# Kernel optimization log

Measured on AMD Instinct MI355X. Metric: run time of the kernel, lower is better.

## Reference

```python
"""Hybrid decoder trunk: 4 layers of an interleaved + parallel hybrid with Hymba-style meta tokens.

Even layers: RG-LRU (Griffin) and chunked gated linear attention (GLA) run as parallel head
groups behind one combined input projection and one output projection. Odd layers: multi-head
latent attention (DeepSeek-V3 MLA) with a decoupled rotary key. Every branch is gated
Mamba-block style by a SiLU path of its own width. Pre-RMSNorm, plain residual adds, final RMSNorm.

Inputs : x (BATCH, SEQ, D_MODEL) float32, positions (BATCH, SEQ) int32, learned parameters.
Output : (BATCH, SEQ, D_MODEL); the 16 prepended meta tokens are dropped.
"""
import jax, jax.numpy as jnp
from jax import lax
import numpy as np

D_MODEL = 1024
BATCH = 8
SEQ = 2048
DEPTH = 4

N_META = 16
EPS = 1e-6
RNN_WIDTH = D_MODEL
RNN_BLOCKS = 8
RNN_BLOCK = RNN_WIDTH // RNN_BLOCKS
CONV_WIDTH = 4
RGLRU_C = 8.0
GLA_HEADS = 4
GLA_DK = D_MODEL // 2 // GLA_HEADS
GLA_DV = D_MODEL // GLA_HEADS
GLA_GATE_RANK = 16
GLA_TAU = 16.0
GLA_CHUNK = 64
MLA_HEADS = 16
MLA_NOPE = 64
MLA_ROPE = 32
MLA_V = 64
MLA_Q_RANK = D_MODEL // 2
MLA_KV_RANK = D_MODEL // 4
ROPE_BASE = 10000.0
Q_BLOCK = 128

N_AB = (DEPTH + 1) // 2
N_C = DEPTH // 2

EVEN_SPLITS = (RNN_WIDTH, RNN_WIDTH, GLA_HEADS * GLA_DK, GLA_HEADS * GLA_DK,
               GLA_HEADS * GLA_DV, GLA_GATE_RANK, GLA_HEADS * GLA_DV)
EVEN_IN = sum(EVEN_SPLITS)
EVEN_MIX = RNN_WIDTH + GLA_HEADS * GLA_DV
ODD_SPLITS = (MLA_Q_RANK, MLA_KV_RANK, MLA_ROPE, MLA_HEADS * MLA_V)
ODD_IN = sum(ODD_SPLITS)
ODD_MIX = MLA_HEADS * MLA_V


def _split(t, sizes):
    idx = np.cumsum(sizes)[:-1].tolist()
    return jnp.split(t, idx, axis=-1)


def rmsnorm(x, g):
    xf = x.astype(jnp.float32)
    y = xf * lax.rsqrt(jnp.mean(xf * xf, axis=-1, keepdims=True) + EPS)
    return (y * g.astype(jnp.float32)).astype(x.dtype)


def apply_rope(x, cos, sin):
    xf = x.astype(jnp.float32)
    x1, x2 = jnp.split(xf, 2, axis=-1)
    return jnp.concatenate([x1 * cos - x2 * sin, x2 * cos + x1 * sin], axis=-1).astype(x.dtype)


def causal_conv(x, w, b):
    T = x.shape[1]
    xp = jnp.pad(x, ((0, 0), (CONV_WIDTH - 1, 0), (0, 0)))
    y = xp[:, 0:T] * w[0]
    for k in range(1, CONV_WIDTH):
        y = y + xp[:, k:k + T] * w[k]
    return y + b


def rglru(x, gate_a_w, gate_a_b, gate_x_w, gate_x_b, lam):
    B, T, _ = x.shape
    xf = x.astype(jnp.float32)
    xb = xf.reshape(B, T, RNN_BLOCKS, RNN_BLOCK)
    r = jax.nn.sigmoid(jnp.einsum('btgi,gij->btgj', xb, gate_a_w.astype(jnp.float32)).reshape(B, T, RNN_WIDTH)
                       + gate_a_b.astype(jnp.float32))
    i = jax.nn.sigmoid(jnp.einsum('btgi,gij->btgj', xb, gate_x_w.astype(jnp.float32)).reshape(B, T, RNN_WIDTH)
                       + gate_x_b.astype(jnp.float32))
    log_a = -RGLRU_C * r * jax.nn.softplus(-lam.astype(jnp.float32))
    a = jnp.exp(log_a)
    u = jnp.sqrt(-jnp.expm1(2.0 * log_a)) * (i * xf)

    def combine(e1, e2):
        a1, b1 = e1
        a2, b2 = e2
        return a1 * a2, a2 * b1 + b2

    _, h = lax.associative_scan(combine, (a, u), axis=1)
    return h.astype(x.dtype)


def gla_chunked(q, k, v, log_alpha):
    B, T, H, DK = q.shape
    DV = v.shape[-1]
    dtype = v.dtype
    pad = (-N_META) % GLA_CHUNK
    padf = lambda t: jnp.pad(t.astype(jnp.float32), ((0, 0), (pad, 0), (0, 0), (0, 0)))
    q, k, v, la = padf(q), padf(k), padf(v), padf(log_alpha)
    Tp = T + pad
    N = Tp // GLA_CHUNK

    def chunks(t):
        return t.reshape(B, N, GLA_CHUNK, H, t.shape[-1]).transpose(1, 0, 3, 2, 4)

    q, k, v, la = chunks(q), chunks(k), chunks(v), chunks(la)
    b = jnp.cumsum(la, axis=3)
    b_last = b[:, :, :, -1:, :]
    q_dec = q * jnp.exp(b)
    k_inv = k * jnp.exp(-b)
    k_end = k * jnp.exp(b_last - b)
    causal = jnp.tril(jnp.ones((GLA_CHUNK, GLA_CHUNK), dtype=bool))
    s = jnp.where(causal, jnp.einsum('nbhcd,nbhsd->nbhcs', q_dec, k_inv), 0.0)
    o_intra = jnp.einsum('nbhcs,nbhse->nbhce', s, v)

    def step(S, inp):
        qd, ke, vv, bl = inp
        o = jnp.einsum('bhcd,bhde->bhce', qd, S)
        S = jnp.exp(bl)[:, :, 0, :, None] * S + jnp.einsum('bhcd,bhce->bhde', ke, vv)
        return S, o

    S0 = jnp.zeros((B, H, DK, DV), jnp.float32)
    _, o_inter = lax.scan(step, S0, (q_dec, k_end, v, b_last))
    o = (o_intra + o_inter).transpose(1, 0, 3, 2, 4).reshape(B, Tp, H, DV)[:, pad:]
    return o.astype(dtype)


def ab_mixer(h, w_in, conv_w, conv_b, gate_a_w, gate_a_b, gate_x_w, gate_x_b, lam,
             alpha_w, alpha_b, gla_norm, w_out):
    B, T, _ = h.shape
    xa, ga, q, k, v, ad, gb = _split(h @ w_in, EVEN_SPLITS)
    ya = rglru(causal_conv(xa, conv_w, conv_b), gate_a_w, gate_a_b, gate_x_w, gate_x_b, lam)
    ya = ya * jax.nn.silu(ga)
    q = q.reshape(B, T, GLA_HEADS, GLA_DK) * (GLA_DK ** -0.5)
    k = k.reshape(B, T, GLA_HEADS, GLA_DK)
    v = v.reshape(B, T, GLA_HEADS, GLA_DV)
    log_alpha = jax.nn.log_sigmoid((ad @ alpha_w + alpha_b).astype(jnp.float32)) / GLA_TAU
    log_alpha = log_alpha.reshape(B, T, GLA_HEADS, GLA_DK)
    ob = rmsnorm(gla_chunked(q, k, v, log_alpha), gla_norm).reshape(B, T, GLA_HEADS * GLA_DV)
    ob = ob * jax.nn.silu(gb)
    return jnp.concatenate([ya, ob], axis=-1) @ w_out


def causal_mla_attention(q_nope, q_rope, k_nope, k_rope, v):
    T = q_nope.shape[1]
    Tp = -(-T // Q_BLOCK) * Q_BLOCK
    padt = lambda t: jnp.pad(t, ((0, 0), (0, Tp - T)) + ((0, 0),) * (t.ndim - 2))
    q_nope, q_rope, k_nope, k_rope, v = map(padt, (q_nope, q_rope, k_nope, k_rope, v))
    scale = (MLA_NOPE + MLA_ROPE) ** -0.5
    outs = []
    for n in range(Tp // Q_BLOCK):
        q0, q1 = n * Q_BLOCK, (n + 1) * Q_BLOCK
        s = (jnp.einsum('bqhd,bkhd->bhqk', q_nope[:, q0:q1], k_nope[:, :q1])
             + jnp.einsum('bqhr,bkr->bhqk', q_rope[:, q0:q1], k_rope[:, :q1]))
        s = s.astype(jnp.float32) * scale
        qi = jnp.arange(q0, q1)[:, None]
        ki = jnp.arange(q1)[None, :]
        s = jnp.where(ki <= qi, s, -jnp.inf)
        p = jax.nn.softmax(s, axis=-1).astype(v.dtype)
        outs.append(jnp.einsum('bhqk,bkhd->bqhd', p, v[:, :q1]))
    return jnp.concatenate(outs, axis=1)[:, :T]


def mla_mixer(h, w_in, q_norm, w_q_up, kv_norm, w_kv_up, w_out, cos, sin):
    B, T, _ = h.shape
    cq, ckv, k_rope, gate = _split(h @ w_in, ODD_SPLITS)
    q = (rmsnorm(cq, q_norm) @ w_q_up).reshape(B, T, MLA_HEADS, MLA_NOPE + MLA_ROPE)
    q_nope, q_rope = q[..., :MLA_NOPE], q[..., MLA_NOPE:]
    kv = (rmsnorm(ckv, kv_norm) @ w_kv_up).reshape(B, T, MLA_HEADS, MLA_NOPE + MLA_V)
    k_nope, v = kv[..., :MLA_NOPE], kv[..., MLA_NOPE:]
    q_rope = apply_rope(q_rope, cos[:, :, None, :], sin[:, :, None, :])
    k_rope = apply_rope(k_rope, cos, sin)
    o = causal_mla_attention(q_nope, q_rope, k_nope, k_rope, v).reshape(B, T, ODD_MIX)
    return (o * jax.nn.silu(gate)) @ w_out


def setup_inputs(seed: int = 0) -> dict:
    key = jax.random.key(seed)
    ks = iter(jax.random.split(key, 32))
    nrm = lambda shape, scale: jax.random.normal(next(ks), shape, jnp.float32) * scale
    u = jax.random.uniform(next(ks), (N_AB, RNN_WIDTH), jnp.float32, 0.9, 0.999)
    s = u ** (1.0 / RGLRU_C)
    lam = jnp.log(s) - jnp.log1p(-s)
    return {
        "x": nrm((BATCH, SEQ, D_MODEL), 1.0),
        "positions": jnp.broadcast_to(jnp.arange(SEQ, dtype=jnp.int32)[None], (BATCH, SEQ)),
        "meta_tokens": nrm((N_META, D_MODEL), 1.0),
        "ab_norm": 1.0 + nrm((N_AB, D_MODEL), 0.1),
        "ab_w_in": nrm((N_AB, D_MODEL, EVEN_IN), D_MODEL ** -0.5),
        "ab_conv_w": nrm((N_AB, CONV_WIDTH, RNN_WIDTH), CONV_WIDTH ** -0.5),
        "ab_conv_b": nrm((N_AB, RNN_WIDTH), 0.01),
        "ab_gate_a_w": nrm((N_AB, RNN_BLOCKS, RNN_BLOCK, RNN_BLOCK), RNN_BLOCK ** -0.5),
        "ab_gate_a_b": nrm((N_AB, RNN_WIDTH), 0.01),
        "ab_gate_x_w": nrm((N_AB, RNN_BLOCKS, RNN_BLOCK, RNN_BLOCK), RNN_BLOCK ** -0.5),
        "ab_gate_x_b": nrm((N_AB, RNN_WIDTH), 0.01),
        "ab_lru_lambda": lam,
        "ab_alpha_w": nrm((N_AB, GLA_GATE_RANK, GLA_HEADS * GLA_DK), GLA_GATE_RANK ** -0.5),
        "ab_alpha_b": nrm((N_AB, GLA_HEADS * GLA_DK), 0.1),
        "ab_gla_norm": 1.0 + nrm((N_AB, GLA_DV), 0.1),
        "ab_w_out": nrm((N_AB, EVEN_MIX, D_MODEL), EVEN_MIX ** -0.5),
        "c_norm": 1.0 + nrm((N_C, D_MODEL), 0.1),
        "c_w_in": nrm((N_C, D_MODEL, ODD_IN), D_MODEL ** -0.5),
        "c_q_norm": 1.0 + nrm((N_C, MLA_Q_RANK), 0.1),
        "c_w_q_up": nrm((N_C, MLA_Q_RANK, MLA_HEADS * (MLA_NOPE + MLA_ROPE)), MLA_Q_RANK ** -0.5),
        "c_kv_norm": 1.0 + nrm((N_C, MLA_KV_RANK), 0.1),
        "c_w_kv_up": nrm((N_C, MLA_KV_RANK, MLA_HEADS * (MLA_NOPE + MLA_V)), MLA_KV_RANK ** -0.5),
        "c_w_out": nrm((N_C, ODD_MIX, D_MODEL), ODD_MIX ** -0.5),
        "final_norm": 1.0 + nrm((D_MODEL,), 0.1),
    }


def reference(x, positions, meta_tokens, ab_norm, ab_w_in, ab_conv_w, ab_conv_b, ab_gate_a_w,
              ab_gate_a_b, ab_gate_x_w, ab_gate_x_b, ab_lru_lambda, ab_alpha_w, ab_alpha_b,
              ab_gla_norm, ab_w_out, c_norm, c_w_in, c_q_norm, c_w_q_up, c_kv_norm, c_w_kv_up,
              c_w_out, final_norm):
    B = x.shape[0]
    meta = jnp.broadcast_to(meta_tokens.astype(x.dtype)[None], (B, N_META, D_MODEL))
    h = jnp.concatenate([meta, x], axis=1)
    meta_pos = jnp.broadcast_to(jnp.arange(N_META, dtype=positions.dtype)[None], (B, N_META))
    pos = jnp.concatenate([meta_pos, positions + N_META], axis=1)
    inv_freq = ROPE_BASE ** (-jnp.arange(0, MLA_ROPE, 2, dtype=jnp.float32) / MLA_ROPE)
    ang = pos.astype(jnp.float32)[..., None] * inv_freq
    cos, sin = jnp.cos(ang), jnp.sin(ang)
    for layer in range(DEPTH):
        j = layer // 2
        if layer % 2 == 0:
            h = h + ab_mixer(rmsnorm(h, ab_norm[j]), ab_w_in[j], ab_conv_w[j], ab_conv_b[j],
                             ab_gate_a_w[j], ab_gate_a_b[j], ab_gate_x_w[j], ab_gate_x_b[j],
                             ab_lru_lambda[j], ab_alpha_w[j], ab_alpha_b[j], ab_gla_norm[j],
                             ab_w_out[j])
        else:
            h = h + mla_mixer(rmsnorm(h, c_norm[j]), c_w_in[j], c_q_norm[j], c_w_q_up[j],
                              c_kv_norm[j], c_w_kv_up[j], c_w_out[j], cos, sin)
    h = rmsnorm(h, final_norm)
    return h[:, N_META:]
```

## Files before the change

### kernel.hip

```cpp
#include <hip/hip_runtime.h>
#include <hip/hip_cooperative_groups.h>
#include <cstdio>
#include <cmath>
namespace cg = cooperative_groups;

typedef unsigned short bf16_t;
typedef short bf16x8 __attribute__((ext_vector_type(8)));
typedef float f32x4 __attribute__((ext_vector_type(4)));
typedef unsigned u32x4 __attribute__((ext_vector_type(4)));
typedef unsigned u32x2 __attribute__((ext_vector_type(2)));

constexpr int T_ = 2064;
constexpr int M_ = 8 * T_;
constexpr int TP_ = 2112;
constexpr float EPS_ = 1e-6f;
constexpr int SMEM_BYTES = 75776;
constexpr float QSCALE_MLA = 0.10206207261596575f * 1.4426950408889634f;

constexpr size_t W_PER_J = 11796480;
constexpr size_t W_IN_E = 0, W_OUT_E = 5373952, W_IN_O = 7471104, W_Q = 9437184, W_KV = 10223616, W_O = 10747904;

struct Params {
  const float* x; const int* positions; const float* meta;
  const float *ab_norm, *ab_w_in, *ab_conv_w, *ab_conv_b, *ab_gate_a_w, *ab_gate_a_b, *ab_gate_x_w, *ab_gate_x_b,
      *ab_lam, *ab_alpha_w, *ab_alpha_b, *ab_gla_norm, *ab_w_out;
  const float *c_norm, *c_w_in, *c_q_norm, *c_w_q_up, *c_kv_norm, *c_w_kv_up, *c_w_out, *final_norm;
  float* out;
  unsigned char* ws;
  float inv_freq[16];
};

struct WS {
  bf16_t *HHI, *HLO; float2* ROPE;
  bf16_t *XA, *GA, *Q, *K, *V, *GB, *AD; float* SSQ; float* BL;
  bf16_t *CQ, *CKV, *GATE, *KR, *QB, *KN, *VT;
  bf16_t* W;
};

__device__ __forceinline__ unsigned char* opaque_ptr(unsigned char* q) {
  unsigned lo = (unsigned)(unsigned long long)q, hi = (unsigned)((unsigned long long)q >> 32);
  asm volatile("" : "+v"(lo), "+v"(hi));
  lo = __builtin_amdgcn_readfirstlane(lo); hi = __builtin_amdgcn_readfirstlane(hi);
  typedef __attribute__((address_space(1))) unsigned char gu8;
  return (unsigned char*)(gu8*)(((unsigned long long)hi << 32) | lo);
}
__device__ __forceinline__ WS make_ws(const Params& p) {
  WS w;
  unsigned char* b = opaque_ptr(p.ws);
  w.HHI = (bf16_t*)b; b += (size_t)M_ * 2048;
  w.HLO = (bf16_t*)b; b += (size_t)M_ * 2048;
  w.ROPE = (float2*)b; b += (size_t)M_ * 128;
  unsigned char* r = b;
  w.XA = (bf16_t*)r; r += (size_t)M_ * 2048;
  w.GA = (bf16_t*)r; r += (size_t)M_ * 2048;
  w.Q = (bf16_t*)r; r += (size_t)M_ * 1024;
  w.K = (bf16_t*)r; r += (size_t)M_ * 1024;
  w.V = (bf16_t*)r; r += (size_t)M_ * 2048;
  w.GB = (bf16_t*)r; r += (size_t)M_ * 2048;
  w.AD = (bf16_t*)r; r += (size_t)M_ * 32;
  w.SSQ = (float*)r; r += (size_t)M_ * 128;
  w.BL = (float*)r; r += (size_t)8 * 4 * 33 * 128 * 4;
  r = b;
  w.CQ = (bf16_t*)r; r += (size_t)M_ * 1024;
  w.CKV = (bf16_t*)r; r += (size_t)M_ * 512;
  w.GATE = (bf16_t*)r; r += (size_t)M_ * 2048;
  w.KR = (bf16_t*)r; r += (size_t)M_ * 64;
  w.QB = (bf16_t*)r; r += (size_t)M_ * 3072;
  w.KN = (bf16_t*)r; r += (size_t)M_ * 2048;
  w.VT = (bf16_t*)r; r += (size_t)128 * 64 * TP_ * 2;
  w.W = (bf16_t*)opaque_ptr((unsigned char*)p.out);
  return w;
}

__device__ __forceinline__ unsigned cvt_pk_bf16(float lo, float hi) {
  unsigned r; asm("v_cvt_pk_bf16_f32 %0, %1, %2" : "=v"(r) : "v"(lo), "v"(hi)); return r;
}
__device__ __forceinline__ float bf2f(bf16_t v) { return __uint_as_float(((unsigned)v) << 16); }
__device__ __forceinline__ float bflo(unsigned v) { return __uint_as_float(v << 16); }
__device__ __forceinline__ float bfhi(unsigned v) { return __uint_as_float(v & 0xffff0000u); }
__device__ __forceinline__ bf16_t f2bf(float f) { return (bf16_t)(cvt_pk_bf16(f, 0.f) & 0xffffu); }
__device__ __forceinline__ float sigmoidf_(float x) { return 1.f / (1.f + __expf(-x)); }
__device__ __forceinline__ float siluf_(float x) { return x / (1.f + __expf(-x)); }
__device__ __forceinline__ bf16x8 as_bf16x8(u32x4 v) { return __builtin_bit_cast(bf16x8, v); }
__device__ __forceinline__ int opaque_tid() { int t = threadIdx.x; asm volatile("" : "+v"(t)); return t; }
__device__ __forceinline__ int xcd_bid(int bid) { const int gpx = gridDim.x >> 3; return (bid & 7) * gpx + (bid >> 3); }
__device__ __forceinline__ int opaque_bid() { int t = blockIdx.x; asm volatile("" : "+s"(t)); return t; }
#define MFMA16(a, b, c) __builtin_amdgcn_mfma_f32_16x16x32_bf16((a), (b), (c), 0, 0, 0)

__shared__ __attribute__((aligned(16))) unsigned char smem[SMEM_BYTES + 16];

#define XB_TMO      128
#define XB_XCNT(j)  (256  + 64 * (j))
#define XB_XSUB(j)  (1280 + 64 * (j))
#define XB_XGEN(j)  (2304 + 64 * (j))
#define XB_TOP      3328
#define XB_TOPGEN   3392
#define XCD_BAR_WORDS 3456
#define XB_SPIN_CAP (1u << 18)
#define LAS __attribute__((address_space(3)))
constexpr size_t BAR_OFF = 260046848;

__device__ __forceinline__ unsigned xb_ld(unsigned* p)              { return __hip_atomic_load(p, __ATOMIC_RELAXED, __HIP_MEMORY_SCOPE_AGENT); }
__device__ __forceinline__ unsigned xb_add(unsigned* p, unsigned v) { return __hip_atomic_fetch_add(p, v, __ATOMIC_RELAXED, __HIP_MEMORY_SCOPE_AGENT); }
__device__ __forceinline__ unsigned xb_xcc_id() { return (unsigned)__builtin_amdgcn_s_getreg((3 << 11) | 20) & 0xFu; }
#define XB_SPIN(cond, bar) do { unsigned _sp = 0; while (cond) { __builtin_amdgcn_s_sleep(1); \
    if ((++_sp & 255u) == 0u) { if (xb_ld(&(bar)[XB_TMO])) break; if (_sp > XB_SPIN_CAP) { atomicAdd(&(bar)[XB_TMO], 1u); break; } } } } while (0)

struct XcdBarrier { unsigned* bar; unsigned x; volatile LAS unsigned* st; };

__device__ __forceinline__ XcdBarrier xcd_barrier_post(unsigned* bar, volatile LAS unsigned* st) {
    XcdBarrier b; b.bar = bar; b.x = xb_xcc_id(); b.st = st;
    if (threadIdx.x == 0) (void)xb_add(&bar[XB_XCNT(b.x)], 1u);
    return b;
}
__device__ __forceinline__ void xcd_barrier_complete(unsigned* bar, unsigned x, unsigned& nloc, unsigned& nx) {
    const unsigned G = gridDim.x * gridDim.y * gridDim.z;
    unsigned sum, cnt, mine, sp = 0u;
    for (;;) {
        sum = 0u; cnt = 0u; mine = 0u;
#pragma unroll
        for (unsigned j = 0; j < 16; ++j) { const unsigned c = xb_ld(&bar[XB_XCNT(j)]); sum += c; cnt += (c > 0u) ? 1u : 0u; mine = (j == x) ? c : mine; }
        if (sum == G) break;
        __builtin_amdgcn_s_sleep(1);
        if ((++sp & 255u) == 0u) { if (xb_ld(&bar[XB_TMO])) break; if (sp > XB_SPIN_CAP) { atomicAdd(&bar[XB_TMO], 1u); break; } }
    }
    nloc = mine > 0u ? mine : 1u; nx = cnt > 0u ? cnt : 1u;
}
__device__ __forceinline__ void xcd_barrier(const XcdBarrier& b) {
    asm volatile("s_waitcnt vmcnt(0)" ::: "memory");
    __syncthreads();
    if (threadIdx.x == 0) {
        unsigned* bar = b.bar;
        __builtin_amdgcn_s_waitcnt(0);
        unsigned nloc = b.st[0], nx = b.st[1];
        if (nloc == 0u) { xcd_barrier_complete(bar, b.x, nloc, nx); b.st[0] = nloc; b.st[1] = nx; }
        const unsigned old = xb_add(&bar[XB_XSUB(b.x)], 1u);
        const unsigned gen = old / nloc;
        if (old + 1u == (gen + 1u) * nloc) {
            __builtin_amdgcn_fence(__ATOMIC_RELEASE, "agent");
            asm volatile("s_waitcnt vmcnt(0)" ::: "memory");
            const unsigned og = xb_add(&bar[XB_TOP], 1u);
            const unsigned tg = og / nx;
            if (og + 1u == (tg + 1u) * nx) xb_add(&bar[XB_TOPGEN], 1u);
            else XB_SPIN(xb_ld(&bar[XB_TOPGEN]) == tg, bar);
            __builtin_amdgcn_fence(__ATOMIC_ACQUIRE, "agent");
            xb_add(&bar[XB_XGEN(b.x)], 1u);
            asm volatile("s_waitcnt vmcnt(0)" ::: "memory");
        } else {
            XB_SPIN(xb_ld(&bar[XB_XGEN(b.x)]) == gen, bar);
            __builtin_amdgcn_fence(__ATOMIC_ACQUIRE, "agent");
            asm volatile("s_waitcnt vmcnt(0)" ::: "memory");
        }
    }
    __syncthreads();
}


__device__ __forceinline__ int map_even_in(int n) { return n < 4096 ? n : (n < 5120 ? n + 16 : (n < 5136 ? n - 1024 : -1)); }
__device__ __forceinline__ int map_odd_in(int n) { return n < 768 ? n : (n < 1792 ? n + 32 : (n < 1824 ? n - 1024 : -1)); }

__device__ __forceinline__ void convert_tile(const float* __restrict__ src, int K, int Nsrc, bf16_t* __restrict__ dst,
                                             int kind, const float* __restrict__ g, int tile) {
  float* tl = (float*)smem;
  const int nkt = K >> 6;
  const int ntile = tile / nkt, ktile = tile - ntile * nkt;
  const int n0 = ntile * 64, k0 = ktile * 64;
  const int tid = opaque_tid();
  const int nl = tid & 63, kq = tid >> 6;
  const int n = n0 + nl;
  const int sc = kind == 0 ? map_even_in(n) : (kind == 1 ? map_odd_in(n) : n);
  float cs = 1.f;
  if (kind == 0 && n >= 2048 && n < 2560) cs = 0.08838834764831845f;
  if (kind == 2) cs = QSCALE_MLA;
#pragma unroll
  for (int i = 0; i < 16; ++i) {
    const int kl = kq + 4 * i;
    float v = 0.f;
    if (sc >= 0) {
      v = src[(size_t)(k0 + kl) * Nsrc + sc] * cs;
      if (g) v *= g[k0 + kl];
    }
    tl[kl * 65 + nl] = v;
  }
  __syncthreads();
#pragma unroll
  for (int i = 0; i < 2; ++i) {
    const int c = tid + 256 * i;
    const int nl2 = c >> 3, kc = c & 7;
    float v[8];
#pragma unroll
    for (int jj = 0; jj < 8; ++jj) v[jj] = tl[(kc * 8 + jj) * 65 + nl2];
    u32x4 pk;
    pk.x = cvt_pk_bf16(v[0], v[1]); pk.y = cvt_pk_bf16(v[2], v[3]); pk.z = cvt_pk_bf16(v[4], v[5]); pk.w = cvt_pk_bf16(v[6], v[7]);
    *(u32x4*)(dst + (size_t)(n0 + nl2) * K + k0 + kc * 8) = pk;
  }
  __syncthreads();
}

__device__ __forceinline__ void phase_prologue(const Params& p, const WS& ws) {
  for (int id = opaque_bid(); id < 5760; id += gridDim.x) {
    const int j = id / 2880; int r = id - j * 2880;
    bf16_t* wb = ws.W + (size_t)j * W_PER_J;
    if (r < 1312) convert_tile(p.ab_w_in + (size_t)j * 1024 * 5136, 1024, 5136, wb + W_IN_E, 0, p.ab_norm + j * 1024, r);
    else if ((r -= 1312) < 512) convert_tile(p.ab_w_out + (size_t)j * 2048 * 1024, 2048, 1024, wb + W_OUT_E, 3, nullptr, r);
    else if ((r -= 512) < 480) convert_tile(p.c_w_in + (size_t)j * 1024 * 1824, 1024, 1824, wb + W_IN_O, 1, p.c_norm + j * 1024, r);
    else if ((r -= 480) < 192) convert_tile(p.c_w_q_up + (size_t)j * 512 * 1536, 512, 1536, wb + W_Q, 2, p.c_q_norm + j * 512, r);
    else if ((r -= 192) < 128) convert_tile(p.c_w_kv_up + (size_t)j * 256 * 2048, 256, 2048, wb + W_KV, 3, p.c_kv_norm + j * 256, r);
    else { r -= 128; convert_tile(p.c_w_out + (size_t)j * 1024 * 1024, 1024, 1024, wb + W_O, 3, nullptr, r); }
  }
  const size_t gtid = (size_t)opaque_bid() * 256 + opaque_tid(), gsz = (size_t)gridDim.x * 256;
  for (size_t idx = gtid; idx < (size_t)M_ * 256; idx += gsz) {
    const int row = (int)(idx >> 8), c4 = (int)(idx & 255);
    const int b = row / T_, t = row - b * T_;
    const float* src = t < 16 ? p.meta + (size_t)t * 1024 : p.x + ((size_t)b * 2048 + (t - 16)) * 1024;
    const float4 v = *(const float4*)(src + c4 * 4);
    u32x2 hi; hi.x = cvt_pk_bf16(v.x, v.y); hi.y = cvt_pk_bf16(v.z, v.w);
    u32x2 lo; lo.x = cvt_pk_bf16(v.x - bflo(hi.x), v.y - bfhi(hi.x)); lo.y = cvt_pk_bf16(v.z - bflo(hi.y), v.w - bfhi(hi.y));
    *(u32x2*)(ws.HHI + (size_t)row * 1024 + c4 * 4) = hi;
    *(u32x2*)(ws.HLO + (size_t)row * 1024 + c4 * 4) = lo;
  }
  for (size_t idx = gtid; idx < (size_t)M_ * 16; idx += gsz) {
    const int row = (int)(idx >> 4), i = (int)(idx & 15);
    const int b = row / T_, t = row - b * T_;
    const int pos = t < 16 ? t : p.positions[b * 2048 + (t - 16)] + 16;
    const float angf = (float)pos * p.inv_freq[i];
    const double rev = (double)angf * 0.15915494309189533577;
    const float fr = (float)(rev - rint(rev));
    ws.ROPE[idx] = make_float2(__builtin_amdgcn_cosf(fr), __builtin_amdgcn_sinf(fr));
  }
}

#ifndef REP_GEMM
#define REP_GEMM 1
#endif
#ifndef REP_ATTN
#define REP_ATTN 1
#endif
#ifndef REP_E2
#define REP_E2 1
#endif
enum { EPI_E1 = 0, EPI_O1 = 1, EPI_Q = 2, EPI_KV = 3, EPI_RES = 4 };

template <int EPI>
__device__ __forceinline__ void gemm_epilogue(const WS& ws, const f32x4 (&acc)[4][4], const float (&rs)[4], int tok0, int n0,
                                              int wm, int wn, int lr, int lq, bool dry) {
  const int tokw = tok0 + wn * 64 + lr;
  const int nw = n0 + wm * 64;
  if (EPI == EPI_E1) {
    bf16_t* dst; int ld, c;
    if (n0 < 1024) { dst = ws.XA; ld = 1024; c = n0; }
    else if (n0 < 2048) { dst = ws.GA; ld = 1024; c = n0 - 1024; }
    else if (n0 < 2560) { dst = ws.Q; ld = 512; c = n0 - 2048; }
    else if (n0 < 3072) { dst = ws.K; ld = 512; c = n0 - 2560; }
    else if (n0 < 4096) { dst = ws.V; ld = 1024; c = n0 - 3072; }
    else if (n0 < 5120) { dst = ws.GB; ld = 1024; c = n0 - 4096; }
    else { dst = ws.AD; ld = 16; c = 0; }
    const bool isad = n0 >= 5120;
#pragma unroll
    for (int ni = 0; ni < 4; ++ni) {
      if (isad && (wm != 0 || ni != 0)) continue;
#pragma unroll
      for (int ti = 0; ti < 4; ++ti) {
        const f32x4 v = acc[ni][ti] * rs[ti];
        u32x2 pk; pk.x = cvt_pk_bf16(v[0], v[1]); pk.y = cvt_pk_bf16(v[2], v[3]);
        *(u32x2*)(dst + (size_t)(tokw + ti * 16) * ld + c + wm * 64 + ni * 16 + 4 * lq) = pk;
      }
    }
  } else if (EPI == EPI_O1) {
    if (n0 < 1792) {
      bf16_t* dst; int ld, c;
      if (n0 < 512) { dst = ws.CQ; ld = 512; c = n0; }
      else if (n0 < 768) { dst = ws.CKV; ld = 256; c = n0 - 512; }
      else { dst = ws.GATE; ld = 1024; c = n0 - 768; }
#pragma unroll
      for (int ni = 0; ni < 4; ++ni)
#pragma unroll
        for (int ti = 0; ti < 4; ++ti) {
          const f32x4 v = acc[ni][ti] * rs[ti];
          u32x2 pk; pk.x = cvt_pk_bf16(v[0], v[1]); pk.y = cvt_pk_bf16(v[2], v[3]);
          *(u32x2*)(dst + (size_t)(tokw + ti * 16) * ld + c + wm * 64 + ni * 16 + 4 * lq) = pk;
        }
    } else if (wm == 0) {
#pragma unroll
      for (int ti = 0; ti < 4; ++ti) {
        const int tok = tokw + ti * 16;
        const f32x4 x1 = acc[0][ti] * rs[ti], x2 = acc[1][ti] * rs[ti];
        float o1[4], o2[4];
#pragma unroll
        for (int jj = 0; jj < 4; ++jj) {
          const float2 cs = ws.ROPE[(size_t)tok * 16 + 4 * lq + jj];
          o1[jj] = x1[jj] * cs.x - x2[jj] * cs.y;
          o2[jj] = x2[jj] * cs.x + x1[jj] * cs.y;
        }
        u32x2 pk; pk.x = cvt_pk_bf16(o1[0], o1[1]); pk.y = cvt_pk_bf16(o1[2], o1[3]);
        *(u32x2*)(ws.KR + (size_t)tok * 32 + 4 * lq) = pk;
        pk.x = cvt_pk_bf16(o2[0], o2[1]); pk.y = cvt_pk_bf16(o2[2], o2[3]);
        *(u32x2*)(ws.KR + (size_t)tok * 32 + 16 + 4 * lq) = pk;
      }
    }
  } else if (EPI == EPI_Q) {
#pragma unroll
    for (int ni = 0; ni < 4; ++ni)
#pragma unroll
      for (int ti = 0; ti < 4; ++ti) {
        const f32x4 v = acc[ni][ti] * rs[ti];
        u32x2 pk; pk.x = cvt_pk_bf16(v[0], v[1]); pk.y = cvt_pk_bf16(v[2], v[3]);
        *(u32x2*)(ws.QB + (size_t)(tokw + ti * 16) * 1536 + nw + ni * 16 + 4 * lq) = pk;
      }
  } else if (EPI == EPI_KV) {
    const int hd = nw >> 7;
    const bool isv = (nw & 127) >= 64;
    if (!isv) {
#pragma unroll
      for (int ni = 0; ni < 4; ++ni)
#pragma unroll
        for (int ti = 0; ti < 4; ++ti) {
          const f32x4 v = acc[ni][ti] * rs[ti];
          u32x2 pk; pk.x = cvt_pk_bf16(v[0], v[1]); pk.y = cvt_pk_bf16(v[2], v[3]);
          *(u32x2*)(ws.KN + (size_t)(tokw + ti * 16) * 1024 + hd * 64 + ni * 16 + 4 * lq) = pk;
        }
    } else {
#pragma unroll
      for (int ti = 0; ti < 4; ++ti) {
        const int tok = tokw + ti * 16;
        const int b = tok / T_, t = tok - b * T_;
        bf16_t* vb = ws.VT + ((size_t)(b * 16 + hd) * 64) * TP_ + t;
#pragma unroll
        for (int ni = 0; ni < 4; ++ni) {
          const f32x4 v = acc[ni][ti] * rs[ti];
#pragma unroll
          for (int jj = 0; jj < 4; ++jj) vb[(size_t)(ni * 16 + 4 * lq + jj) * TP_] = f2bf(v[jj]);
        }
      }
    }
  } else {
#pragma unroll
    for (int ni = 0; ni < 4; ++ni)
#pragma unroll
      for (int ti = 0; ti < 4; ++ti) {
        const size_t off = (size_t)(tokw + ti * 16) * 1024 + nw + ni * 16 + 4 * lq;
        const u32x2 hi = *(const u32x2*)(ws.HHI + off), lo = *(const u32x2*)(ws.HLO + off);
        const float h0 = bflo(hi.x) + bflo(lo.x) + acc[ni][ti][0], h1 = bfhi(hi.x) + bfhi(lo.x) + acc[ni][ti][1];
        const float h2 = bflo(hi.y) + bflo(lo.y) + acc[ni][ti][2], h3 = bfhi(hi.y) + bfhi(lo.y) + acc[ni][ti][3];
        u32x2 nh; nh.x = cvt_pk_bf16(h0, h1); nh.y = cvt_pk_bf16(h2, h3);
        u32x2 nl; nl.x = cvt_pk_bf16(h0 - bflo(nh.x), h1 - bfhi(nh.x)); nl.y = cvt_pk_bf16(h2 - bflo(nh.y), h3 - bfhi(nh.y));
        if (!dry) { *(u32x2*)(ws.HHI + off) = nh; *(u32x2*)(ws.HLO + off) = nl; }
      }
  }
}

__device__ __forceinline__ float sumsq8(bf16x8 v) {
  const u32x4 u = __builtin_bit_cast(u32x4, v);
  float s = 0.f, t;
  t = bflo(u.x); s += t * t; t = bfhi(u.x); s += t * t; t = bflo(u.y); s += t * t; t = bfhi(u.y); s += t * t;
  t = bflo(u.z); s += t * t; t = bfhi(u.z); s += t * t; t = bflo(u.w); s += t * t; t = bfhi(u.w); s += t * t;
  return s;
}
__device__ __forceinline__ void tile_of(int pos, int ntn, int& mt, int& nt) {
  const int full = 128 * ntn;
  if (pos < full) { const int panel = pos / (8 * ntn); const int rem = pos - panel * 8 * ntn; nt = rem >> 3; mt = panel * 8 + (rem & 7); }
  else { mt = 128; nt = pos - full; }
}
template <bool RS, int EPI>
__device__ __forceinline__ void gemm_stream(const WS& ws, const bf16_t* A0, const bf16_t* A1, int lda, int ktsplit, int kstride,
                                            const bf16_t* __restrict__ W, int K, float invK, int ntn, int ntiles, int bid, bool dry) {
  unsigned char* As = smem;
  unsigned char* Bs = smem + 32768;
  const int tid = opaque_tid(), lane = tid & 63, w = tid >> 6, wm = w >> 1, wn = w & 1, lr = lane & 15, lq = lane >> 4;
  const int G = gridDim.x;
  const int nk = K >> 6;
  if (bid < ntiles) {
    const int my_tiles = (ntiles - 1 - bid) / G + 1;
// ... 360 lines not shown
    for (int ks = 0; ks < 4; ++ks)
#pragma unroll
      for (int mt = 0; mt < 2; ++mt) {
        const bf16x8 sf = *(const bf16x8*)(STs + (16 * mt + lr) * 136 + 32 * ks + 8 * lq);
        oacc[mt] = MFMA16(sf, xq[ks], oacc[mt]);
      }
    {
      const int t = 64 * c - 48 + irow;
      float sq = 0.f;
#pragma unroll
      for (int mt = 0; mt < 2; ++mt) sq += oacc[mt][0] * oacc[mt][0] + oacc[mt][1] * oacc[mt][1] + oacc[mt][2] * oacc[mt][2] + oacc[mt][3] * oacc[mt][3];
      sq += __shfl_xor(sq, 16); sq += __shfl_xor(sq, 32);
      if (t >= 0 && !dry) {
        const size_t row = (size_t)(b * T_ + t);
#pragma unroll
        for (int mt = 0; mt < 2; ++mt) {
          u32x2 pk; pk.x = cvt_pk_bf16(oacc[mt][0], oacc[mt][1]); pk.y = cvt_pk_bf16(oacc[mt][2], oacc[mt][3]);
          *(u32x2*)(ws.V + row * 1024 + hd * 256 + sl * 32 + 16 * mt + 4 * lq) = pk;
        }
        if (lq == 0) ws.SSQ[row * 32 + hd * 8 + sl] = sq;
      }
    }
    __syncthreads();
#pragma unroll
    for (int ntl = 0; ntl < 2; ++ntl) {
#pragma unroll
      for (int ks = 0; ks < 2; ++ks) {
        const bf16x8 kf = *(const bf16x8*)(KIT + (16 * (2 * w + ntl) + lr) * 72 + (((4 * ks + lq) ^ (((16 * (2 * w + ntl) + lr) >> 3) & 7)) << 3));
#pragma unroll
        for (int mt = 0; mt < 2; ++mt) {
          const bf16x8 vf = *(const bf16x8*)(VTs + (16 * mt + lr) * 72 + (((4 * ks + lq) ^ (((16 * mt + lr) >> 3) & 3)) << 3));
          sacc[mt][ntl] = MFMA16(vf, kf, sacc[mt][ntl]);
        }
      }
      const float e = ntl ? eb1 : eb0;
#pragma unroll
      for (int mt = 0; mt < 2; ++mt) {
        sacc[mt][ntl] = sacc[mt][ntl] * e;
#pragma unroll
        for (int jj = 0; jj < 4; ++jj) STs[(16 * mt + 4 * lq + jj) * 136 + 16 * (2 * w + ntl) + lr] = f2bf(sacc[mt][ntl][jj]);
      }
    }
    __syncthreads();
  }
}

__device__ __forceinline__ void rglru_unit(const Params& p, const WS& ws, int j, int u, bool dry = false) {
  const int jq = u & 3, g = (u >> 2) & 7, b = u >> 5;
  bf16_t* XC = (bf16_t*)smem;
  bf16_t* WG = XC + 64 * 136;
  float* AUa = (float*)(smem + 34816);
  float* AUu = AUa + 64 * 33;
  float* SEGA = AUu + 64 * 33;
  float* SEGH = SEGA + 256;
  float* CARRY = SEGH + 256;
  const int tid = opaque_tid(), lane = tid & 63, w = tid >> 6, lr = lane & 15, lq = lane >> 4;
#pragma unroll 4
  for (int i = 0; i < 32; ++i) {
    const int e = tid + 256 * i;
    const int gate = e >> 12, k = (e >> 5) & 127, n = e & 31;
    const float* gw = gate ? p.ab_gate_x_w : p.ab_gate_a_w;
    WG[(gate * 32 + n) * 136 + k] = f2bf(gw[((size_t)(j * 8 + g) * 128 + k) * 128 + 32 * jq + n]);
  }
  if (tid < 32) CARRY[tid] = 0.f;
  const int cc = tid & 15, rb = 4 * (tid >> 4);
  float cw[4][8], cb[8];
#pragma unroll
  for (int e = 0; e < 8; ++e) {
    cb[e] = p.ab_conv_b[j * 1024 + 128 * g + 8 * cc + e];
#pragma unroll
    for (int k = 0; k < 4; ++k) cw[k][e] = p.ab_conv_w[(size_t)(j * 4 + k) * 1024 + 128 * g + 8 * cc + e];
  }
  float ba[2][4], bx[2][4], sp[2][4];
#pragma unroll
  for (int mt = 0; mt < 2; ++mt)
#pragma unroll
    for (int jj = 0; jj < 4; ++jj) {
      const int ch = j * 1024 + 128 * g + 32 * jq + 16 * mt + 4 * lq + jj;
      ba[mt][jj] = p.ab_gate_a_b[ch]; bx[mt][jj] = p.ab_gate_x_b[ch];
      sp[mt][jj] = 8.f * log1pf(__expf(-p.ab_lam[ch]));
    }
  const int sc = tid & 31, ssg = tid >> 5;
  u32x4 xin[7];
  bf16_t gav[8];
  auto prefetch = [&](int tile) {
    const int t0 = 64 * tile;
#pragma unroll
    for (int m = 0; m < 7; ++m) {
      const int tt = t0 + rb - 3 + m;
      xin[m] = (u32x4){0, 0, 0, 0};
      if (tt >= 0 && tt < T_) xin[m] = *(const u32x4*)(ws.XA + (size_t)(b * T_ + tt) * 1024 + 128 * g + 8 * cc);
    }
#pragma unroll
    for (int i = 0; i < 8; ++i) {
      const int t = t0 + 8 * ssg + i;
      gav[i] = 0;
      if (t < T_) gav[i] = ws.GA[(size_t)(b * T_ + t) * 1024 + 128 * g + 32 * jq + sc];
    }
  };
  prefetch(0);
  __syncthreads();
#pragma unroll 1
  for (int tile = 0; tile < 33; ++tile) {
    const int t0 = 64 * tile;
#pragma unroll
    for (int r = 0; r < 4; ++r) {
      float y[8];
#pragma unroll
      for (int e = 0; e < 8; ++e) y[e] = cb[e];
#pragma unroll
      for (int k = 0; k < 4; ++k) {
        const u32x4 xv = xin[r + k];
        y[0] += cw[k][0] * bflo(xv.x); y[1] += cw[k][1] * bfhi(xv.x);
        y[2] += cw[k][2] * bflo(xv.y); y[3] += cw[k][3] * bfhi(xv.y);
        y[4] += cw[k][4] * bflo(xv.z); y[5] += cw[k][5] * bfhi(xv.z);
        y[6] += cw[k][6] * bflo(xv.w); y[7] += cw[k][7] * bfhi(xv.w);
      }
      u32x4 pk; pk.x = cvt_pk_bf16(y[0], y[1]); pk.y = cvt_pk_bf16(y[2], y[3]); pk.z = cvt_pk_bf16(y[4], y[5]); pk.w = cvt_pk_bf16(y[6], y[7]);
      *(u32x4*)(XC + (rb + r) * 136 + 8 * cc) = pk;
    }
    float gcur[8];
#pragma unroll
    for (int i = 0; i < 8; ++i) gcur[i] = bf2f(gav[i]);
    __syncthreads();
    if (tile + 1 < 33) prefetch(tile + 1);
    {
      f32x4 ga_[2][2];
#pragma unroll
      for (int a = 0; a < 2; ++a)
#pragma unroll
        for (int bb = 0; bb < 2; ++bb) ga_[a][bb] = (f32x4){0.f, 0.f, 0.f, 0.f};
#pragma unroll
      for (int ks = 0; ks < 4; ++ks) {
        const bf16x8 xf = *(const bf16x8*)(XC + (16 * w + lr) * 136 + 32 * ks + 8 * lq);
#pragma unroll
        for (int gate = 0; gate < 2; ++gate)
#pragma unroll
          for (int mt = 0; mt < 2; ++mt) {
            const bf16x8 wf = *(const bf16x8*)(WG + (gate * 32 + 16 * mt + lr) * 136 + 32 * ks + 8 * lq);
            ga_[gate][mt] = MFMA16(wf, xf, ga_[gate][mt]);
          }
      }
      const int tok = 16 * w + lr;
#pragma unroll
      for (int mt = 0; mt < 2; ++mt)
#pragma unroll
        for (int jj = 0; jj < 4; ++jj) {
          const int n = 16 * mt + 4 * lq + jj;
          const float xcv = bf2f(XC[tok * 136 + 32 * jq + n]);
          const float r = sigmoidf_(ga_[0][mt][jj] + ba[mt][jj]);
          const float ig = sigmoidf_(ga_[1][mt][jj] + bx[mt][jj]);
          const float la = -r * sp[mt][jj];
          const float a = __expf(la);
          const float mult = sqrtf(fmaxf(-expm1f(2.f * la), 0.f));
          AUa[tok * 33 + n] = a;
          AUu[tok * 33 + n] = mult * ig * xcv;
        }
    }
    __syncthreads();
    {
      float A = 1.f, Hh = 0.f;
#pragma unroll
      for (int i = 0; i < 8; ++i) {
        const float a = AUa[(8 * ssg + i) * 33 + sc], uu = AUu[(8 * ssg + i) * 33 + sc];
        Hh = a * Hh + uu; A *= a;
      }
      SEGA[ssg * 32 + sc] = A; SEGH[ssg * 32 + sc] = Hh;
    }
    __syncthreads();
    float hin = CARRY[sc];
#pragma unroll
    for (int s2 = 0; s2 < 7; ++s2)
      if (s2 < ssg) hin = SEGA[s2 * 32 + sc] * hin + SEGH[s2 * 32 + sc];
    __syncthreads();
    {
      float h = hin;
#pragma unroll
      for (int i = 0; i < 8; ++i) {
        const float a = AUa[(8 * ssg + i) * 33 + sc], uu = AUu[(8 * ssg + i) * 33 + sc];
        h = a * h + uu;
        const int t = t0 + 8 * ssg + i;
        if (t < T_ && !dry) ws.GA[(size_t)(b * T_ + t) * 1024 + 128 * g + 32 * jq + sc] = f2bf(h * siluf_(gcur[i]));
      }
      if (ssg == 7) CARRY[sc] = h;
    }
  }
  __syncthreads();
}

__device__ __forceinline__ void phase_gla_norm(const Params& p, const WS& ws, int j) {
  const size_t gtid = (size_t)opaque_bid() * 256 + opaque_tid(), gsz = (size_t)gridDim.x * 256;
  const float* gn = p.ab_gla_norm + j * 256;
  for (size_t idx = gtid; idx < (size_t)M_ * 128; idx += gsz) {
    const size_t row = idx >> 7; const int c8 = (int)(idx & 127); const int hd = c8 >> 5; const int dv = (c8 & 31) * 8;
    const float4 s0 = *(const float4*)(ws.SSQ + row * 32 + hd * 8), s1 = *(const float4*)(ws.SSQ + row * 32 + hd * 8 + 4);
    const float ssum = (s0.x + s0.y + s0.z + s0.w) + (s1.x + s1.y + s1.z + s1.w);
    const float rstd = rsqrtf(ssum * (1.f / 256.f) + EPS_);
    const u32x4 ov = *(const u32x4*)(ws.V + row * 1024 + c8 * 8);
    const u32x4 gv = *(const u32x4*)(ws.GB + row * 1024 + c8 * 8);
    const float4 g0 = *(const float4*)(gn + dv), g1 = *(const float4*)(gn + dv + 4);
    float o[8] = {bflo(ov.x), bfhi(ov.x), bflo(ov.y), bfhi(ov.y), bflo(ov.z), bfhi(ov.z), bflo(ov.w), bfhi(ov.w)};
    const float gg[8] = {bflo(gv.x), bfhi(gv.x), bflo(gv.y), bfhi(gv.y), bflo(gv.z), bfhi(gv.z), bflo(gv.w), bfhi(gv.w)};
    const float nn[8] = {g0.x, g0.y, g0.z, g0.w, g1.x, g1.y, g1.z, g1.w};
#pragma unroll
    for (int e = 0; e < 8; ++e) o[e] = o[e] * rstd * nn[e] * siluf_(gg[e]);
    u32x4 pk; pk.x = cvt_pk_bf16(o[0], o[1]); pk.y = cvt_pk_bf16(o[2], o[3]); pk.z = cvt_pk_bf16(o[4], o[5]); pk.w = cvt_pk_bf16(o[6], o[7]);
    *(u32x4*)(ws.V + row * 1024 + c8 * 8) = pk;
  }
}

__device__ __forceinline__ void attn_unit(const WS& ws, int u, bool dry = false) {
  const int qb = 16 - (u >> 7); const int bh = u & 127; const int hd = bh & 15, b = bh >> 4;
  bf16_t* Kt = (bf16_t*)smem;
  bf16_t* Vl = Kt + 2 * 64 * 104;
  const int tid = opaque_tid(), lane = tid & 63, w = tid >> 6, lr = lane & 15, lq = lane >> 4;
  const int q0 = 128 * qb;
  int nkt = 2 * qb + 2; if (nkt > 33) nkt = 33;
  bf16x8 xq[2][3];
  int qi[2];
#pragma unroll
  for (int nt = 0; nt < 2; ++nt) {
    qi[nt] = q0 + 32 * w + 16 * nt + lr;
    const int qc = qi[nt] < T_ ? qi[nt] : T_ - 1;
#pragma unroll
    for (int ks = 0; ks < 2; ++ks)
      xq[nt][ks] = *(const bf16x8*)(ws.QB + (size_t)(b * T_ + qc) * 1536 + hd * 96 + 32 * ks + 8 * lq);
    {
      const u32x4 raw = *(const u32x4*)(ws.QB + (size_t)(b * T_ + qc) * 1536 + hd * 96 + 64 + 8 * lq);
      u32x4 oth;
      oth.x = __shfl_xor(raw.x, 32); oth.y = __shfl_xor(raw.y, 32); oth.z = __shfl_xor(raw.z, 32); oth.w = __shfl_xor(raw.w, 32);
      const float sgn = lq < 2 ? -1.f : 1.f;
      const float2* rp = ws.ROPE + (size_t)(b * T_ + qc) * 16 + 8 * (lq & 1);
      const unsigned rw[4] = {raw.x, raw.y, raw.z, raw.w}, ow[4] = {oth.x, oth.y, oth.z, oth.w};
      unsigned res[4];
#pragma unroll
      for (int e = 0; e < 4; ++e) {
        const float2 c0 = rp[2 * e], c1 = rp[2 * e + 1];
        const float r0 = bflo(rw[e]) * c0.x + sgn * bflo(ow[e]) * c0.y;
        const float r1 = bfhi(rw[e]) * c1.x + sgn * bfhi(ow[e]) * c1.y;
        res[e] = cvt_pk_bf16(r0, r1);
      }
      xq[nt][2] = as_bf16x8((u32x4){res[0], res[1], res[2], res[3]});
    }
  }
  float mrun[2] = {-INFINITY, -INFINITY}, lsum[2] = {0.f, 0.f};
  f32x4 oacc[4][2];
#pragma unroll
  for (int a = 0; a < 4; ++a)
#pragma unroll
    for (int bb = 0; bb < 2; ++bb) oacc[a][bb] = (f32x4){0.f, 0.f, 0.f, 0.f};
  u32x4 kreg[3], vreg[2];
  const bf16_t* vbase = ws.VT + ((size_t)(b * 16 + hd) * 64) * TP_;
  auto loadg = [&](int kt) {
#pragma unroll
    for (int i = 0; i < 3; ++i) {
      const int ci = tid + 256 * i; const int key = ci / 12, ch = ci - key * 12;
      int gk = 64 * kt + key; if (gk > T_ - 1) gk = T_ - 1;
      const bf16_t* src = ch < 8 ? ws.KN + (size_t)(b * T_ + gk) * 1024 + hd * 64 + ch * 8
                                 : ws.KR + (size_t)(b * T_ + gk) * 32 + (ch - 8) * 8;
      kreg[i] = *(const u32x4*)src;
    }
#pragma unroll
    for (int i = 0; i < 2; ++i) {
      const int ci = tid + 256 * i; const int dv = ci >> 3, ch = ci & 7;
      vreg[i] = *(const u32x4*)(vbase + (size_t)dv * TP_ + 64 * kt + ch * 8);
      if (64 * kt + ch * 8 >= T_) vreg[i] = (u32x4){0u, 0u, 0u, 0u};
    }
  };
  auto stores = [&](int buf) {
#pragma unroll
    for (int i = 0; i < 3; ++i) {
      const int ci = tid + 256 * i; const int key = ci / 12, ch = ci - key * 12;
      *(u32x4*)(Kt + buf * 64 * 104 + key * 104 + ch * 8) = kreg[i];
    }
#pragma unroll
    for (int i = 0; i < 2; ++i) {
      const int ci = tid + 256 * i; const int dv = ci >> 3, ch = ci & 7;
      *(u32x4*)(Vl + buf * 64 * 72 + dv * 72 + ch * 8) = vreg[i];
    }
  };
  loadg(0);
  stores(0);
  __syncthreads();
#pragma unroll 1
  for (int kt = 0; kt < nkt; ++kt) {
    const int buf = kt & 1;
    if (kt + 1 < nkt) loadg(kt + 1);
    const bf16_t* Kb = Kt + buf * 64 * 104;
    const bf16_t* Vb = Vl + buf * 64 * 72;
    f32x4 s[4][2];
#pragma unroll
    for (int mt = 0; mt < 4; ++mt) {
      s[mt][0] = (f32x4){0.f, 0.f, 0.f, 0.f}; s[mt][1] = (f32x4){0.f, 0.f, 0.f, 0.f};
#pragma unroll
      for (int ks = 0; ks < 3; ++ks) {
        const bf16x8 kf = *(const bf16x8*)(Kb + (16 * mt + lr) * 104 + 32 * ks + 8 * lq);
        s[mt][0] = MFMA16(kf, xq[0][ks], s[mt][0]);
        s[mt][1] = MFMA16(kf, xq[1][ks], s[mt][1]);
      }
    }
    if (kt >= 2 * qb) {
#pragma unroll
      for (int mt = 0; mt < 4; ++mt)
#pragma unroll
        for (int nt = 0; nt < 2; ++nt)
#pragma unroll
          for (int jj = 0; jj < 4; ++jj) {
            const int key = 64 * kt + 16 * mt + 4 * lq + jj;
            if (key > qi[nt]) s[mt][nt][jj] = -INFINITY;
          }
    }
    bf16x8 pf[2][2];
#pragma unroll
    for (int nt = 0; nt < 2; ++nt) {
      float mx = -INFINITY;
#pragma unroll
      for (int mt = 0; mt < 4; ++mt) mx = fmaxf(mx, fmaxf(fmaxf(s[mt][nt][0], s[mt][nt][1]), fmaxf(s[mt][nt][2], s[mt][nt][3])));
      mx = fmaxf(mx, __shfl_xor(mx, 16)); mx = fmaxf(mx, __shfl_xor(mx, 32));
      const float mnew = fmaxf(mrun[nt], mx);
      const float alpha = __builtin_amdgcn_exp2f(mrun[nt] - mnew);
      mrun[nt] = mnew;
      float ps = 0.f;
#pragma unroll
      for (int mt = 0; mt < 4; ++mt)
#pragma unroll
        for (int jj = 0; jj < 4; ++jj) { const float pv = __builtin_amdgcn_exp2f(s[mt][nt][jj] - mnew); s[mt][nt][jj] = pv; ps += pv; }
      lsum[nt] = lsum[nt] * alpha + ps;
#pragma unroll
      for (int mt = 0; mt < 4; ++mt) oacc[mt][nt] = oacc[mt][nt] * alpha;
#pragma unroll
      for (int ks = 0; ks < 2; ++ks) {
        u32x4 pk;
        pk.x = cvt_pk_bf16(s[2 * ks][nt][0], s[2 * ks][nt][1]); pk.y = cvt_pk_bf16(s[2 * ks][nt][2], s[2 * ks][nt][3]);
        pk.z = cvt_pk_bf16(s[2 * ks + 1][nt][0], s[2 * ks + 1][nt][1]); pk.w = cvt_pk_bf16(s[2 * ks + 1][nt][2], s[2 * ks + 1][nt][3]);
        pf[nt][ks] = as_bf16x8(pk);
      }
    }
#pragma unroll
    for (int mt = 0; mt < 4; ++mt)
#pragma unroll
      for (int ks = 0; ks < 2; ++ks) {
        const u32x2 lo = *(const u32x2*)(Vb + (16 * mt + lr) * 72 + 32 * ks + 4 * lq);
        const u32x2 hi = *(const u32x2*)(Vb + (16 * mt + lr) * 72 + 32 * ks + 16 + 4 * lq);
        const bf16x8 vf = as_bf16x8((u32x4){lo.x, lo.y, hi.x, hi.y});
        oacc[mt][0] = MFMA16(vf, pf[0][ks], oacc[mt][0]);
// ... 181 lines not shown
```

Measured before the change: 2.765 ms.

## Use fast reciprocal in sigmoid/SiLU, batch prologue loads, approximate expm1, unroll norm loop

Replaces the IEEE divides in sigmoid and SiLU with the hardware reciprocal instruction. Restructures the prologue fp32-to-bf16 hi/lo split loop so each thread issues four independent loads before converting. Swaps expm1f in the RG-LRU multiplier for a short Taylor series near zero and 1-a*a elsewhere. Adds an unroll pragma to the GLA norm loop. The approximations slightly change numerics: reciprocal precision, and reduced accuracy of 1-a*a for mid-range inputs.

```diff
diff --git a/kernel.hip b/kernel.hip
--- a/kernel.hip
+++ b/kernel.hip
@@ -79,8 +79,8 @@
 __device__ __forceinline__ float bflo(unsigned v) { return __uint_as_float(v << 16); }
 __device__ __forceinline__ float bfhi(unsigned v) { return __uint_as_float(v & 0xffff0000u); }
 __device__ __forceinline__ bf16_t f2bf(float f) { return (bf16_t)(cvt_pk_bf16(f, 0.f) & 0xffffu); }
-__device__ __forceinline__ float sigmoidf_(float x) { return 1.f / (1.f + __expf(-x)); }
-__device__ __forceinline__ float siluf_(float x) { return x / (1.f + __expf(-x)); }
+__device__ __forceinline__ float sigmoidf_(float x) { return __builtin_amdgcn_rcpf(1.f + __expf(-x)); }
+__device__ __forceinline__ float siluf_(float x) { return x * __builtin_amdgcn_rcpf(1.f + __expf(-x)); }
 __device__ __forceinline__ bf16x8 as_bf16x8(u32x4 v) { return __builtin_bit_cast(bf16x8, v); }
 __device__ __forceinline__ int opaque_tid() { int t = threadIdx.x; asm volatile("" : "+v"(t)); return t; }
 __device__ __forceinline__ int xcd_bid(int bid) { const int gpx = gridDim.x >> 3; return (bid & 7) * gpx + (bid >> 3); }
@@ -209,15 +209,30 @@
     else { r -= 128; convert_tile(p.c_w_out + (size_t)j * 1024 * 1024, 1024, 1024, wb + W_O, 3, nullptr, r); }
   }
   const size_t gtid = (size_t)opaque_bid() * 256 + opaque_tid(), gsz = (size_t)gridDim.x * 256;
-  for (size_t idx = gtid; idx < (size_t)M_ * 256; idx += gsz) {
-    const int row = (int)(idx >> 8), c4 = (int)(idx & 255);
-    const int b = row / T_, t = row - b * T_;
-    const float* src = t < 16 ? p.meta + (size_t)t * 1024 : p.x + ((size_t)b * 2048 + (t - 16)) * 1024;
-    const float4 v = *(const float4*)(src + c4 * 4);
-    u32x2 hi; hi.x = cvt_pk_bf16(v.x, v.y); hi.y = cvt_pk_bf16(v.z, v.w);
-    u32x2 lo; lo.x = cvt_pk_bf16(v.x - bflo(hi.x), v.y - bfhi(hi.x)); lo.y = cvt_pk_bf16(v.z - bflo(hi.y), v.w - bfhi(hi.y));
-    *(u32x2*)(ws.HHI + (size_t)row * 1024 + c4 * 4) = hi;
-    *(u32x2*)(ws.HLO + (size_t)row * 1024 + c4 * 4) = lo;
+  for (size_t idx0 = gtid; idx0 < (size_t)M_ * 256; idx0 += 4 * gsz) {
+    float4 v4[4];
+#pragma unroll
+    for (int q = 0; q < 4; ++q) {
+      const size_t idx = idx0 + q * gsz;
+      v4[q] = make_float4(0.f, 0.f, 0.f, 0.f);
+      if (idx < (size_t)M_ * 256) {
+        const int row = (int)(idx >> 8), c4 = (int)(idx & 255);
+        const int b = row / T_, t = row - b * T_;
+        const float* src = t < 16 ? p.meta + (size_t)t * 1024 : p.x + ((size_t)b * 2048 + (t - 16)) * 1024;
+        v4[q] = *(const float4*)(src + c4 * 4);
+      }
+    }
+#pragma unroll
+    for (int q = 0; q < 4; ++q) {
+      const size_t idx = idx0 + q * gsz;
+      if (idx < (size_t)M_ * 256) {
+        const float4 v = v4[q];
+        u32x2 hi; hi.x = cvt_pk_bf16(v.x, v.y); hi.y = cvt_pk_bf16(v.z, v.w);
+        u32x2 lo; lo.x = cvt_pk_bf16(v.x - bflo(hi.x), v.y - bfhi(hi.x)); lo.y = cvt_pk_bf16(v.z - bflo(hi.y), v.w - bfhi(hi.y));
+        *(u32x2*)(ws.HHI + idx * 4) = hi;
+        *(u32x2*)(ws.HLO + idx * 4) = lo;
+      }
+    }
   }
   for (size_t idx = gtid; idx < (size_t)M_ * 16; idx += gsz) {
     const int row = (int)(idx >> 4), i = (int)(idx & 15);
@@ -884,7 +899,9 @@
           const float ig = sigmoidf_(ga_[1][mt][jj] + bx[mt][jj]);
           const float la = -r * sp[mt][jj];
           const float a = __expf(la);
-          const float mult = sqrtf(fmaxf(-expm1f(2.f * la), 0.f));
+          const float x2 = 2.f * la;
+          const float om = x2 > -0.02f ? -x2 * (1.f + 0.5f * x2 * (1.f + x2 * (1.f / 3.f))) : 1.f - a * a;
+          const float mult = sqrtf(fmaxf(om, 0.f));
           AUa[tok * 33 + n] = a;
           AUu[tok * 33 + n] = mult * ig * xcv;
         }
@@ -923,6 +940,7 @@
 __device__ __forceinline__ void phase_gla_norm(const Params& p, const WS& ws, int j) {
   const size_t gtid = (size_t)opaque_bid() * 256 + opaque_tid(), gsz = (size_t)gridDim.x * 256;
   const float* gn = p.ab_gla_norm + j * 256;
+#pragma unroll 4
   for (size_t idx = gtid; idx < (size_t)M_ * 128; idx += gsz) {
     const size_t row = idx >> 7; const int c8 = (int)(idx & 127); const int hd = c8 >> 5; const int dv = (c8 & 31) * 8;
     const float4 s0 = *(const float4*)(ws.SSQ + row * 32 + hd * 8), s1 = *(const float4*)(ws.SSQ + row * 32 + hd * 8 + 4);
```

Result: faster. 2.645 ms (-4.4%).
